# Kernel tuning notes

Measured on AMD Instinct MI355X. Metric: run time of the kernel, lower is better.

Reference implementation:

```python
import jax
import jax.numpy as jnp
from jax import lax

D_MODEL = 1024
BATCH = 2
SEQ = 8192
DEPTH = 4
DEC_BATCH = 32
DEC_SEQ = 1
PAST_LEN = 8192

N_HEADS = 8
HEAD_DIM = 64
D_ATTN = N_HEADS * HEAD_DIM
D_POOL = D_MODEL - D_ATTN
POOL_WINDOWS = (2, 4, 8, 16)
N_POOL_GROUPS = len(POOL_WINDOWS)
POOL_GROUP_DIM = D_POOL // N_POOL_GROUPS
POOL_BUF = max(POOL_WINDOWS) - 1
DILATION_PATTERNS = ((128, 1), (512, 4), (2048, 16))
MAX_WINDOW = max(w for w, _ in DILATION_PATTERNS)
BLOCK = 128
D_IN = 3 * D_ATTN + D_POOL
D_FF = 4 * D_MODEL
D_PLE = 256
EPS = 1e-6
NEG_INF = -1e30
ATTN_SCALE = HEAD_DIM ** -0.5


def rmsnorm(x, g):
    xf = x.astype(jnp.float32)
    y = xf * lax.rsqrt(jnp.mean(xf * xf, axis=-1, keepdims=True) + EPS)
    return (y * g.astype(jnp.float32)).astype(x.dtype)


def _project(xn, w_in):
    B, T, _ = xn.shape
    proj = xn @ w_in
    q = proj[..., :D_ATTN].reshape(B, T, N_HEADS, HEAD_DIM)
    k = proj[..., D_ATTN:2 * D_ATTN].reshape(B, T, N_HEADS, HEAD_DIM)
    v = proj[..., 2 * D_ATTN:3 * D_ATTN].reshape(B, T, N_HEADS, HEAD_DIM)
    u = proj[..., 3 * D_ATTN:]
    return q, k, v, u


def _dilated_attn_prompt(q, k, v, window, dil):
    B, S, H, E = q.shape
    span = window // dil
    lc = -(-S // (dil * BLOCK)) * BLOCK
    nb = lc // BLOCK
    pad = lc * dil - S

    def to_classes(t):
        t = jnp.pad(t, ((0, 0), (0, pad), (0, 0), (0, 0)))
        t = t.reshape(B, lc, dil, H, E).transpose(0, 2, 3, 1, 4)
        return t.reshape(B, dil, H, nb, BLOCK, E)

    def with_prev(t):
        prev = jnp.pad(t, ((0, 0), (0, 0), (0, 0), (1, 0), (0, 0), (0, 0)))[:, :, :, :nb]
        return jnp.concatenate([prev, t], axis=4)

    qb = to_classes(q)
    kb = with_prev(to_classes(k))
    vb = with_prev(to_classes(v))
    s = jnp.einsum('bdhnqe,bdhnke->bdhnqk', qb, kb).astype(jnp.float32) * ATTN_SCALE
    qi = jnp.arange(BLOCK)[:, None]
    kj = jnp.arange(2 * BLOCK)[None, :] - BLOCK
    rel = qi - kj
    key_idx = jnp.arange(nb)[:, None, None] * BLOCK + kj[None]
    mask = (rel >= 0) & (rel <= span) & (key_idx >= 0)
    s = jnp.where(mask, s, NEG_INF)
    m = jnp.max(s, axis=-1, keepdims=True)
    p = jnp.exp(s - m)
    den = jnp.sum(p, axis=-1)
    o = jnp.einsum('bdhnqk,bdhnke->bdhnqe', p, vb.astype(jnp.float32)) / den[..., None]
    lse = m[..., 0] + jnp.log(den)
    o = o.reshape(B, dil, H, lc, E).transpose(0, 3, 1, 2, 4).reshape(B, lc * dil, H, E)[:, :S]
    lse = lse.reshape(B, dil, H, lc).transpose(0, 3, 1, 2).reshape(B, lc * dil, H)[:, :S]
    return o, lse


def _dilated_attn_sample(q, k_ext, v_ext, window, dil):
    T = q.shape[1]
    n_hist = k_ext.shape[1] - T
    span = window // dil
    idx = (n_hist + jnp.arange(T))[:, None] - dil * jnp.arange(span + 1)[None, :]
    valid = idx >= 0
    idx = jnp.maximum(idx, 0)
    kg = k_ext[:, idx]
    vg = v_ext[:, idx]
    s = jnp.einsum('bthe,btkhe->bthk', q, kg).astype(jnp.float32) * ATTN_SCALE
    s = jnp.where(valid[None, :, None, :], s, NEG_INF)
    m = jnp.max(s, axis=-1, keepdims=True)
    p = jnp.exp(s - m)
    den = jnp.sum(p, axis=-1)
    o = jnp.einsum('bthk,btkhe->bthe', p, vg.astype(jnp.float32)) / den[..., None]
    lse = m[..., 0] + jnp.log(den)
    return o, lse


def _pool_mix(u_ext, n_new, pool_w, pool_scale):
    B, R, _ = u_ext.shape
    uf = u_ext.astype(jnp.float32)
    cs = jnp.pad(jnp.cumsum(uf, axis=1), ((0, 0), (1, 0), (0, 0)))
    rows = jnp.arange(R - n_new, R)
    cur = uf[:, R - n_new:]
    groups = []
    for g, w in enumerate(POOL_WINDOWS):
        sl = slice(g * POOL_GROUP_DIM, (g + 1) * POOL_GROUP_DIM)
        lo = jnp.maximum(rows + 1 - w, 0)
        cnt = (rows + 1 - lo).astype(jnp.float32)
        mean = (cs[:, rows + 1, sl] - cs[:, lo, sl]) / cnt[None, :, None]
        groups.append(mean - cur[..., sl])
    z = jnp.stack(groups, axis=2)
    y = jnp.einsum('bngc,gcd->bngd', z, pool_w.astype(jnp.float32))
    y = y.reshape(B, n_new, D_POOL) * pool_scale.astype(jnp.float32)
    return y.astype(u_ext.dtype)


def _mixer_out(outs, lses, pooled, w_out):
    wts = jax.nn.softmax(jnp.stack(lses, axis=0), axis=0)
    attn = jnp.einsum('gbth,gbthe->bthe', wts, jnp.stack(outs, axis=0))
    B, T = attn.shape[:2]
    attn = attn.reshape(B, T, D_ATTN).astype(pooled.dtype)
    return jnp.concatenate([attn, pooled], axis=-1) @ w_out


def _mlp(h, g, w_up, w_down):
    a = jax.nn.relu(rmsnorm(h, g) @ w_up)
    return (a * a) @ w_down


def _ple(h, p, g, w_gate, w_ple):
    gate = jax.nn.sigmoid(rmsnorm(h, g) @ w_gate)
    return (p @ w_ple) * gate


def setup_inputs(seed: int = 0) -> dict:
    key = jax.random.key(seed)
    ks = jax.random.split(key, 20)
    nrm = jax.random.normal
    w_buf = min(MAX_WINDOW, PAST_LEN)
    return {
        'x_prompt': nrm(ks[0], (BATCH, SEQ, D_MODEL), jnp.float32),
        'x_sample': nrm(ks[1], (DEC_BATCH, DEC_SEQ, D_MODEL), jnp.float32),
        'cache_attn_kv': nrm(ks[2], (DEPTH, DEC_BATCH, w_buf, 2, N_HEADS, HEAD_DIM), jnp.float32),
        'state_pool': nrm(ks[3], (DEPTH, DEC_BATCH, POOL_BUF, D_POOL), jnp.float32),
        'p_prompt': nrm(ks[4], (DEPTH, BATCH, SEQ, D_PLE), jnp.float32),
        'p_sample': nrm(ks[5], (DEPTH, DEC_BATCH, DEC_SEQ, D_PLE), jnp.float32),
        'norm_attn_g': 1.0 + 0.05 * nrm(ks[6], (DEPTH, D_MODEL), jnp.float32),
        'w_in': nrm(ks[7], (DEPTH, D_MODEL, D_IN), jnp.float32) * D_MODEL ** -0.5,
        'pool_w': nrm(ks[8], (DEPTH, N_POOL_GROUPS, POOL_GROUP_DIM, POOL_GROUP_DIM), jnp.float32) * POOL_GROUP_DIM ** -0.5,
        'pool_scale': 1.0 + 0.1 * nrm(ks[9], (DEPTH, D_POOL), jnp.float32),
        'w_out': nrm(ks[10], (DEPTH, D_MODEL, D_MODEL), jnp.float32) * D_MODEL ** -0.5,
        'norm_mlp_g': 1.0 + 0.05 * nrm(ks[11], (DEPTH, D_MODEL), jnp.float32),
        'w_up': nrm(ks[12], (DEPTH, D_MODEL, D_FF), jnp.float32) * D_MODEL ** -0.5,
        'w_down': nrm(ks[13], (DEPTH, D_FF, D_MODEL), jnp.float32) * D_FF ** -0.5,
        'ple_norm_g': 1.0 + 0.05 * nrm(ks[14], (DEPTH, D_MODEL), jnp.float32),
        'w_ple_gate': nrm(ks[15], (DEPTH, D_MODEL, D_MODEL), jnp.float32) * D_MODEL ** -0.5,
        'w_ple': nrm(ks[16], (DEPTH, D_PLE, D_MODEL), jnp.float32) * D_PLE ** -0.5,
        'final_norm_g': 1.0 + 0.05 * nrm(ks[17], (D_MODEL,), jnp.float32),
    }


def reference(x_prompt, x_sample, cache_attn_kv, state_pool, p_prompt, p_sample,
              norm_attn_g, w_in, pool_w, pool_scale, w_out, norm_mlp_g, w_up, w_down,
              ple_norm_g, w_ple_gate, w_ple, final_norm_g):
    hp = x_prompt
    hs = x_sample
    S = x_prompt.shape[1]
    T = x_sample.shape[1]
    kv_keep = min(MAX_WINDOW, S)
    kv_p_list, kv_s_list, pool_p_list, pool_s_list = [], [], [], []
    for i in range(DEPTH):
        q, k, v, u = _project(rmsnorm(hp, norm_attn_g[i]), w_in[i])
        outs, lses = [], []
        for window, dil in DILATION_PATTERNS:
            o, l = _dilated_attn_prompt(q, k, v, window, dil)
            outs.append(o)
            lses.append(l)
        pooled = _pool_mix(u, S, pool_w[i], pool_scale[i])
        hp = hp + _mixer_out(outs, lses, pooled, w_out[i])
        hp = hp + _mlp(hp, norm_mlp_g[i], w_up[i], w_down[i])
        hp = hp + _ple(hp, p_prompt[i], ple_norm_g[i], w_ple_gate[i], w_ple[i])
        kv_p_list.append(jnp.stack([k, v], axis=2)[:, S - kv_keep:])
        pool_p_list.append(u[:, S - POOL_BUF:])

        q, k, v, u = _project(rmsnorm(hs, norm_attn_g[i]), w_in[i])
        kv_c = cache_attn_kv[i].astype(k.dtype)
        k_ext = jnp.concatenate([kv_c[:, :, 0], k], axis=1)
        v_ext = jnp.concatenate([kv_c[:, :, 1], v], axis=1)
        outs, lses = [], []
        for window, dil in DILATION_PATTERNS:
            o, l = _dilated_attn_sample(q, k_ext, v_ext, window, dil)
            outs.append(o)
            lses.append(l)
        u_ext = jnp.concatenate([state_pool[i].astype(u.dtype), u], axis=1)
        pooled = _pool_mix(u_ext, T, pool_w[i], pool_scale[i])
        hs = hs + _mixer_out(outs, lses, pooled, w_out[i])
        hs = hs + _mlp(hs, norm_mlp_g[i], w_up[i], w_down[i])
        hs = hs + _ple(hs, p_sample[i], ple_norm_g[i], w_ple_gate[i], w_ple[i])
        kv_s_list.append(jnp.stack([k, v], axis=2))
        pool_s_list.append(u_ext[:, -POOL_BUF:])

    y_prompt = rmsnorm(hp, final_norm_g)
    y_sample = rmsnorm(hs, final_norm_g)
    kv_prompt = jnp.stack(kv_p_list, axis=0)
    kv_sample = jnp.stack(kv_s_list, axis=0)
    pool_prompt = jnp.stack(pool_p_list, axis=0)
    pool_sample = jnp.stack(pool_s_list, axis=0)
    return (y_prompt, y_sample, kv_prompt, kv_sample, pool_prompt, pool_sample)
```

## Files before the change

kernel.hip:

```cpp
#include <hip/hip_runtime.h>
#include <cstdio>
#include <cstdint>
#ifndef MK_SPLIT
#define MK_SPLIT 0
#endif
constexpr int NWAVES = 8;

constexpr int NL = 4, NB = 2, SEQ = 8192, M = NB * SEQ, D = 1024, DIN = 2048, DFF = 4096, DPLE = 256, SB = 32, WBUF = 2048, PBUF = 15, DP = 512;
constexpr float QSCALE = 0.125f * 1.4426950408889634f;
constexpr int N_PHASES = 2 + 6 * NL;
constexpr size_t O_YP = 0, O_YS = (size_t)M * D, O_KVP = O_YS + (size_t)SB * D, O_KVS = O_KVP + (size_t)NL * NB * WBUF * 1024, O_PP = O_KVS + (size_t)NL * SB * 1024,
                 O_PS = O_PP + (size_t)NL * NB * PBUF * DP, O_END = O_PS + (size_t)NL * SB * PBUF * DP;
static_assert(O_END == 34762752, "d_out size");

constexpr size_t MiB = 1u << 20, KiB = 1u << 10;
constexpr size_t WS_CTL = 0, CTL_ZERO_BYTES = 1 * MiB;
constexpr size_t WS_W = 2 * MiB, W_LAYER = 25 * MiB;
constexpr size_t W_IN = 0, W_OUT = 4 * MiB, W_UP = 6 * MiB, W_DN = 14 * MiB, W_GT = 22 * MiB, W_PL = 24 * MiB;
constexpr size_t WS_HB0 = 104 * MiB, WS_HB1 = 136 * MiB;
constexpr size_t WS_H = 168 * MiB;
constexpr size_t WS_QKVU = 232 * MiB;
constexpr size_t WS_AO = 296 * MiB;
constexpr size_t WS_ACT = 328 * MiB;
constexpr size_t WS_PE = 456 * MiB;
// ... 245 lines not shown
#pragma unroll
                for (int n = 0; n < 2; ++n) acc[a][b][m][n] = (f32x4){0.f, 0.f, 0.f, 0.f};
    bf16x8 At[4][2], B0[2][2], B1[2][2];
    const char* cA = (const char*)g.A + (size_t)cur.pm * tstep; const char* cB = (const char*)g.Bt + (size_t)cur.pn * tstep;
    S.a_ready(cur);
    if constexpr (SP2) {
        PG8_STAGE(PG8_SB(0, 0), cB, voffB); PG8_STAGE(PG8_SB(0, 1), cB + hstep, voffB); PG8_STAGE(PG8_SA(0, 0), cA, voffA); PG8_STAGE(PG8_SA(0, 1), cA + hstep, voffA);
        if (wr == 1) PG8_BAR;
        PG8_WAIT_V(2); PG8_BAR;
        PG8_STAGE(PG8_SB(1, 0), cB + kstep, voffB); PG8_STAGE(PG8_SA(1, 0), cA + kstep, voffA); PG8_STAGE(PG8_SB(1, 1), cB + hstep + kstep, voffB);
        PG8_WAIT_V(6); PG8_BAR;
    } else {
        PG8_STAGE(PG8_SB(0, 0), cB, voffB); PG8_STAGE(PG8_SA(0, 0), cA, voffA); PG8_STAGE(PG8_SB(0, 1), cB + hstep, voffB); PG8_STAGE(PG8_SA(0, 1), cA + hstep, voffA);
        if (wr == 1) PG8_BAR;
        PG8_WAIT_V(4); PG8_BAR;
        PG8_STAGE(PG8_SB(1, 0), cB + kstep, voffB); PG8_STAGE(PG8_SA(1, 0), cA + kstep, voffA); PG8_STAGE(PG8_SB(1, 1), cB + hstep + kstep, voffB);
        PG8_WAIT_V(6); PG8_BAR;
    }
    for (;;) {
        const bool has_next = S.next(ui + 1, nxt);
        const char* nA = has_next ? (const char*)g.A + (size_t)nxt.pm * tstep : cA; const char* nB = has_next ? (const char*)g.Bt + (size_t)nxt.pn * tstep : cB;
        for (int t = 0; t < nt; t += 2) {
            const bool last = (t == nt - 2);
            const char* a1 = cA + (size_t)(t + 1) * kstep;
            const char* a2 = last ? nA : cA + (size_t)(t + 2) * kstep; const char* b2 = last ? nB : cB + (size_t)(t + 2) * kstep;
            const char* a3 = a2 + kstep; const char* b3 = b2 + kstep;
            if (last && has_next) S.a_ready(nxt);
            if constexpr (SP2) {
            PG8_LDB(B0, 0, 0); PG8_LDB(B1, 0, 1); PG8_SCHED; PG8_LDA(At, 0, 0); PG8_STAGE(PG8_SA(1, 1), a1 + hstep, voffA);
            PG8_WAIT_V(8); PG8_WAIT_L(0); PG8_BAR; PG8_MMA(0, 0, At, B0); PG8_MMA(0, 1, At, B1); PG8_BAR; PG8_SCHED;
            PG8_LDA(At, 0, 1); PG8_STAGE(PG8_SB(0, 0), b2, voffB); PG8_STAGE(PG8_SB(0, 1), b2 + hstep, voffB); PG8_STAGE(PG8_SA(0, 0), a2, voffA);
            PG8_WAIT_V(8); PG8_WAIT_L(0); PG8_BAR; PG8_MMA(1, 0, At, B0); PG8_MMA(1, 1, At, B1); PG8_BAR; PG8_SCHED;
            PG8_LDB(B0, 1, 0); PG8_LDB(B1, 1, 1); PG8_SCHED; PG8_LDA(At, 1, 0); PG8_STAGE(PG8_SA(0, 1), a2 + hstep, voffA);
            PG8_WAIT_V(8); PG8_WAIT_L(0); PG8_BAR; PG8_MMA(0, 0, At, B0); PG8_MMA(0, 1, At, B1); PG8_BAR; PG8_SCHED;
            PG8_LDA(At, 1, 1); PG8_STAGE(PG8_SB(1, 0), b3, voffB); PG8_STAGE(PG8_SB(1, 1), b3 + hstep, voffB); PG8_STAGE(PG8_SA(1, 0), a3, voffA);
            PG8_WAIT_V(8); PG8_WAIT_L(0); PG8_BAR; PG8_MMA(1, 0, At, B0); PG8_MMA(1, 1, At, B1); PG8_BAR; PG8_SCHED;
            } else {
            PG8_LDB(B0, 0, 0); PG8_SCHED; PG8_LDA(At, 0, 0); PG8_STAGE(PG8_SA(1, 1), a1 + hstep, voffA);
            PG8_WAIT_L(8); PG8_BAR; PG8_WAIT_L(0); PG8_MMA(0, 0, At, B0); PG8_BAR; PG8_SCHED;
            PG8_LDB(B1, 0, 1); PG8_STAGE(PG8_SB(0, 0), b2, voffB);
            PG8_BAR; PG8_WAIT_L(0); PG8_MMA(0, 1, At, B1); PG8_BAR;
            PG8_LDA(At, 0, 1); PG8_STAGE(PG8_SA(0, 0), a2, voffA);
            PG8_BAR; PG8_WAIT_L(0); PG8_MMA(1, 0, At, B0); PG8_BAR; PG8_SCHED;
            PG8_STAGE(PG8_SB(0, 1), b2 + hstep, voffB);
            PG8_WAIT_V(6); PG8_BAR; PG8_MMA(1, 1, At, B1); PG8_BAR;
            PG8_LDB(B0, 1, 0); PG8_SCHED; PG8_LDA(At, 1, 0); PG8_STAGE(PG8_SA(0, 1), a2 + hstep, voffA);
            PG8_WAIT_L(8); PG8_BAR; PG8_WAIT_L(0); PG8_MMA(0, 0, At, B0); PG8_BAR; PG8_SCHED;
            PG8_LDB(B1, 1, 1); PG8_STAGE(PG8_SB(1, 0), b3, voffB);
            PG8_BAR; PG8_WAIT_L(0); PG8_MMA(0, 1, At, B1); PG8_BAR;
            PG8_LDA(At, 1, 1); PG8_STAGE(PG8_SA(1, 0), a3, voffA);
            PG8_BAR; PG8_WAIT_L(0); PG8_MMA(1, 0, At, B0); PG8_BAR; PG8_SCHED;
            PG8_STAGE(PG8_SB(1, 1), b3 + hstep, voffB);
            PG8_WAIT_V(6); PG8_BAR; PG8_MMA(1, 1, At, B1); PG8_BAR;
            }
        }
        if constexpr (ALIGN_EPI) { if (wr == 0) PG8_BAR; }
        if constexpr (!Epi::AFTER_DRAIN) { E(acc, cur, wr, wc, fr, fq); S.done(cur); }
        if (!has_next) break;
#pragma unroll
        for (int a = 0; a < 2; ++a)
#pragma unroll
            for (int b = 0; b < 2; ++b)
#pragma unroll
                for (int m = 0; m < 4; ++m)
#pragma unroll
                    for (int n = 0; n < 2; ++n) acc[a][b][m][n] = (f32x4){0.f, 0.f, 0.f, 0.f};
        cur = nxt; cA = nA; cB = nB; ++ui;
        if constexpr (ALIGN_EPI) { if (wr == 1) PG8_BAR; }
    }
    PG8_WAIT_V(0);
    if constexpr (!ALIGN_EPI) { if (wr == 0) PG8_BAR; }
    PG8_BAR;
    if constexpr (Epi::AFTER_DRAIN) { E.fused(acc, cur, wr, wc, fr, fq, lds, wid, lane); S.done(cur); }
#undef PG8_SA
#undef PG8_SB
#undef PG8_STAGE
#undef PG8_LDA
#undef PG8_LDB
#undef PG8_MMA
#undef PG8_WAIT_V
#undef PG8_WAIT_L
#undef PG8_BAR
#undef PG8_SCHED
}
}
#define XB_TMO      128
#define XB_XCNT(j)  (256  + 64 * (j))
#define XB_XSUB(j)  (1280 + 64 * (j))
#define XB_XGEN(j)  (2304 + 64 * (j))
#define XB_TOP      3328
#define XB_TOPGEN   3392
#define XCD_BAR_WORDS 3456
#define XB_SPIN_CAP (1u << 18)

__device__ __forceinline__ unsigned xb_ld(unsigned* p)              { return __hip_atomic_load(p, __ATOMIC_RELAXED, __HIP_MEMORY_SCOPE_AGENT); }
__device__ __forceinline__ unsigned xb_add(unsigned* p, unsigned v) { return __hip_atomic_fetch_add(p, v, __ATOMIC_RELAXED, __HIP_MEMORY_SCOPE_AGENT); }
__device__ __forceinline__ unsigned xb_xcc_id() { return (unsigned)__builtin_amdgcn_s_getreg((3 << 11) | 20) & 0xFu; }
#define XB_SPIN(cond, bar) do { unsigned _sp = 0; while (cond) { __builtin_amdgcn_s_sleep(1); \
    if ((++_sp & 255u) == 0u) { if (xb_ld(&(bar)[XB_TMO])) break; if (_sp > XB_SPIN_CAP) { atomicAdd(&(bar)[XB_TMO], 1u); break; } } } } while (0)

struct XcdBarrier {
    unsigned* bar; unsigned x;
    volatile LAS unsigned* st;
};

__device__ __forceinline__ XcdBarrier xcd_barrier_post(unsigned* bar, volatile LAS unsigned* st) {
    XcdBarrier b; b.bar = bar; b.x = xb_xcc_id(); b.st = st;
    if (threadIdx.x == 0) (void)xb_add(&bar[XB_XCNT(b.x)], 1u);
    return b;
}
__device__ __forceinline__ void xcd_barrier_complete(unsigned* bar, unsigned x, unsigned& nloc, unsigned& nx) {
    const unsigned G = gridDim.x * gridDim.y * gridDim.z;
    unsigned sum, cnt, mine, sp = 0u;
    for (;;) {
        sum = 0u; cnt = 0u; mine = 0u;
#pragma unroll
        for (unsigned j = 0; j < 16; ++j) { const unsigned c = xb_ld(&bar[XB_XCNT(j)]); sum += c; cnt += (c > 0u) ? 1u : 0u; mine = (j == x) ? c : mine; }
        if (sum == G) break;
        __builtin_amdgcn_s_sleep(1);
        if ((++sp & 255u) == 0u) { if (xb_ld(&bar[XB_TMO])) break; if (sp > XB_SPIN_CAP) { atomicAdd(&bar[XB_TMO], 1u); break; } }
    }
    nloc = mine > 0u ? mine : 1u; nx = cnt > 0u ? cnt : 1u;
}

__device__ __forceinline__ void xcd_barrier(const XcdBarrier& b) {
    asm volatile("s_waitcnt vmcnt(0)" ::: "memory");
    __syncthreads();
    if (threadIdx.x == 0) {
        unsigned* bar = b.bar;
        __builtin_amdgcn_s_waitcnt(0);
        unsigned nloc = b.st[0], nx = b.st[1];
        if (nloc == 0u) { xcd_barrier_complete(bar, b.x, nloc, nx); b.st[0] = nloc; b.st[1] = nx; }
        const unsigned old = xb_add(&bar[XB_XSUB(b.x)], 1u);
        const unsigned gen = old / nloc;
        if (old + 1u == (gen + 1u) * nloc) {
            __builtin_amdgcn_fence(__ATOMIC_RELEASE, "agent");
            asm volatile("s_waitcnt vmcnt(0)" ::: "memory");
            const unsigned og = xb_add(&bar[XB_TOP], 1u);
            const unsigned tg = og / nx;
            if (og + 1u == (tg + 1u) * nx) xb_add(&bar[XB_TOPGEN], 1u);
            else XB_SPIN(xb_ld(&bar[XB_TOPGEN]) == tg, bar);
            __builtin_amdgcn_fence(__ATOMIC_ACQUIRE, "agent");
            xb_add(&bar[XB_XGEN(b.x)], 1u);
            asm volatile("s_waitcnt vmcnt(0)" ::: "memory");
        } else {
            XB_SPIN(xb_ld(&bar[XB_XGEN(b.x)]) == gen, bar);
            __builtin_amdgcn_fence(__ATOMIC_ACQUIRE, "agent");
            asm volatile("s_waitcnt vmcnt(0)" ::: "memory");
        }
    }
    __syncthreads();
}

__device__ __forceinline__ void tr_item(const float* __restrict__ W, int N, const float* __restrict__ g, bf16* __restrict__ WT, int ldk, int item, int lane) {
    const int nblk = N >> 6, kb = item / nblk, nb = item - kb * nblk, k0 = kb << 6, n = (nb << 6) + lane;
    const float* src = W + (size_t)k0 * N + n;
    float v[64];
#pragma unroll
    for (int i = 0; i < 64; ++i) v[i] = src[(size_t)i * N];
    if (g) {
#pragma unroll
        for (int i = 0; i < 64; ++i) v[i] *= g[k0 + i];
    }
    v4u* dst = (v4u*)(WT + (size_t)n * ldk + k0);
#pragma unroll
    for (int j = 0; j < 8; ++j) { v4u o; o.x = pk2(v[8 * j], v[8 * j + 1]); o.y = pk2(v[8 * j + 2], v[8 * j + 3]); o.z = pk2(v[8 * j + 4], v[8 * j + 5]); o.w = pk2(v[8 * j + 6], v[8 * j + 7]); dst[j] = o; }
}
__device__ __forceinline__ void fold_item(const float* __restrict__ pw, const float* __restrict__ scale, const float* __restrict__ wout, bf16* __restrict__ WT, LAS float* scr, int item, int lane) {
    const int kb = item >> 4, nb = item & 15, kp0 = kb << 5, g = kp0 >> 7, c0 = kp0 & 127, n = (nb << 6) + lane;
    const f32x4* psrc = (const f32x4*)(pw + (size_t)(g * 128 + c0) * 128);
#pragma unroll
    for (int i = 0; i < 16; ++i) *(LAS f32x4*)(scr + (i * 64 + lane) * 4) = psrc[i * 64 + lane];
    LDS_WAIT(); asm volatile("" ::: "memory");
    const float* wsrc = wout + (size_t)(512 + g * 128) * 1024 + n;
    const float* ssrc = scale + g * 128;
    float acc[32];
#pragma unroll
    for (int i = 0; i < 32; ++i) acc[i] = 0.f;
    for (int d4 = 0; d4 < 32; ++d4) {
        const f32x4 s4 = *(const f32x4*)(ssrc + 4 * d4);
        const float v0 = wsrc[(size_t)(4 * d4 + 0) * 1024] * s4[0], v1 = wsrc[(size_t)(4 * d4 + 1) * 1024] * s4[1], v2 = wsrc[(size_t)(4 * d4 + 2) * 1024] * s4[2], v3 = wsrc[(size_t)(4 * d4 + 3) * 1024] * s4[3];
#pragma unroll
        for (int i = 0; i < 32; ++i) { const f32x4 p = *(const LAS f32x4*)(scr + i * 128 + 4 * d4); acc[i] += (p[0] * v0 + p[1] * v1) + (p[2] * v2 + p[3] * v3); }
    }
    v4u* dst = (v4u*)(WT + (size_t)n * 1024 + 512 + kp0);
#pragma unroll
    for (int j = 0; j < 4; ++j) { v4u o; o.x = pk2(acc[8 * j], acc[8 * j + 1]); o.y = pk2(acc[8 * j + 2], acc[8 * j + 3]); o.z = pk2(acc[8 * j + 4], acc[8 * j + 5]); o.w = pk2(acc[8 * j + 6], acc[8 * j + 7]); dst[j] = o; }
    LDS_WAIT(); asm volatile("" ::: "memory");
}
__device__ __forceinline__ void xrow_item(const float* __restrict__ xrow, bf16* __restrict__ orow, float* __restrict__ ssrow, int nss, float* __restrict__ copy, int lane) {
    const f32x4* xr = (const f32x4*)xrow + lane;
    f32x4 v[4]; float s = 0.f;
#pragma unroll
    for (int j = 0; j < 4; ++j) { v[j] = xr[64 * j]; s += (v[j][0] * v[j][0] + v[j][1] * v[j][1]) + (v[j][2] * v[j][2] + v[j][3] * v[j][3]); }
    s = wave_sum(s);
    v2u* o8 = (v2u*)orow + lane;
#pragma unroll
    for (int j = 0; j < 4; ++j) { v2u o; o.x = pk2(v[j][0], v[j][1]); o.y = pk2(v[j][2], v[j][3]); o8[64 * j] = o; }
    if (copy) {
#pragma unroll
        for (int j = 0; j < 4; ++j) ((f32x4*)copy + lane)[64 * j] = v[j];
    }
    if (lane < nss) ssrow[lane] = (lane == 0) ? s : 0.f;
}
__device__ __forceinline__ void cvt_item(const float* __restrict__ src, bf16* __restrict__ dst, int item, int lane) {
    const size_t idx = (size_t)item * 512 + lane * 8;
    const f32x4 a = *(const f32x4*)(src + idx), b = *(const f32x4*)(src + idx + 4);
    v4u o; o.x = pk2(a[0], a[1]); o.y = pk2(a[2], a[3]); o.z = pk2(b[0], b[1]); o.w = pk2(b[2], b[3]);
    *(v4u*)(dst + idx) = o;
}
__device__ __forceinline__ void final_row(const float* __restrict__ hrow, float rstd, const float* __restrict__ gf, float* __restrict__ yrow, int lane) {
#pragma unroll
    for (int j = 0; j < 4; ++j) { const f32x4 v = ((const f32x4*)hrow + lane)[64 * j], gg = ((const f32x4*)gf + lane)[64 * j]; ((f32x4*)yrow + lane)[64 * j] = v * rstd * gg; }
}

__device__ __forceinline__ void final_row_bf(const bf16* __restrict__ hrow, float rstd, const float* __restrict__ gf, float* __restrict__ yrow, int lane) {
#pragma unroll
    for (int j = 0; j < 2; ++j) { const v4u x = ((const v4u*)hrow + lane)[64 * j]; const f32x4 g0 = ((const f32x4*)gf)[(64 * j + lane) * 2], g1 = ((const f32x4*)gf)[(64 * j + lane) * 2 + 1];
        f32x4 a = {bflo(x.x), bfhi(x.x), bflo(x.y), bfhi(x.y)}, b = {bflo(x.z), bfhi(x.z), bflo(x.w), bfhi(x.w)};
        ((f32x4*)yrow)[(64 * j + lane) * 2] = a * rstd * g0; ((f32x4*)yrow)[(64 * j + lane) * 2 + 1] = b * rstd * g1; }
}

__device__ __forceinline__ int crow(int i, int hi) { return (i & 3) + 8 * (i >> 2) + 4 * hi; }
__device__ __forceinline__ s16x4 vtr(LAS unsigned char* p) { typedef short v4i16_t __attribute__((ext_vector_type(4))); return __builtin_bit_cast(s16x4, __builtin_amdgcn_ds_read_tr16_b64_v4i16((LAS v4i16_t*)p)); }
__device__ __forceinline__ unsigned cvtpk(float lo, float hi) { typedef float f2 __attribute__((ext_vector_type(2))); typedef __bf16 b2 __attribute__((ext_vector_type(2))); f2 v = {lo, hi}; b2 b = __builtin_convertvector(v, b2); return __builtin_bit_cast(unsigned, b); }
__device__ __forceinline__ void attn_tile(const bf16* __restrict__ X  , int h, int dsh, int r, int c0, LAS unsigned char* vst  ,
                                          bf16* __restrict__ OP  , float* __restrict__ LS  , int lane) {
    const int r32 = lane & 31, hi = lane >> 5;
    const int nskip = (c0 < 128) ? ((128 - c0) >> 5) : 0;
    const float NEG = -1e30f;
    bf16x8 qf[4];
    { const bf16* qp = X + (size_t)(((c0 + r32) << dsh) + r) * 2048 + h * 64 + 8 * hi;
#pragma unroll
      for (int ds = 0; ds < 4; ++ds) qf[ds] = *(const bf16x8*)(qp + 16 * ds); }
    f32x16 s[5];
#pragma unroll
    for (int blk = 0; blk < 5; ++blk) {
        if (blk >= nskip) {
            const int kc = c0 - 128 + 32 * blk + r32;
            const bf16* kp = X + (size_t)((kc << dsh) + r) * 2048 + 512 + h * 64 + 8 * hi;
            f32x16 a;
#pragma unroll
            for (int i = 0; i < 16; ++i) a[i] = 0.f;
#pragma unroll
            for (int ds = 0; ds < 4; ++ds) a = __builtin_amdgcn_mfma_f32_32x32x16_bf16(*(const bf16x8*)(kp + 16 * ds), qf[ds], a, 0, 0, 0);
            s[blk] = a;
        } else {
#pragma unroll
            for (int i = 0; i < 16; ++i) s[blk][i] = NEG;
        }
    }
#pragma unroll
    for (int i = 0; i < 16; ++i) { const int kr = crow(i, hi); if (kr < r32) s[0][i] = NEG; if (kr > r32) s[4][i] = NEG; }
    float m = s[4][0];
#pragma unroll
    for (int blk = 0; blk < 5; ++blk)
#pragma unroll
        for (int i = 0; i < 16; ++i) m = fmaxf(m, s[blk][i]);
    m = fmaxf(m, __shfl_xor(m, 32));
    float l = 0.f;
#pragma unroll
    for (int blk = 0; blk < 5; ++blk)
#pragma unroll
        for (int i = 0; i < 16; ++i) { const float p = __builtin_amdgcn_exp2f(s[blk][i] - m); s[blk][i] = p; l += p; }
    l += __shfl_xor(l, 32);
    f32x16 o[2];
#pragma unroll
    for (int i = 0; i < 16; ++i) { o[0][i] = 0.f; o[1][i] = 0.f; }
    const int vrow8 = (lane >> 2) & 7, vc = (lane & 3) + 4 * (lane >> 5);
    const int vb = (4 * hi + ((lane & 15) >> 2)) * 64 + ((lane >> 4) & 1) * 32 + (lane & 3) * 8;
#pragma unroll
    for (int blk = 0; blk < 5; ++blk) {
        if (blk >= nskip) {
            LAS unsigned char* buf = vst + (blk & 1) * 4096;
            const int kb = c0 - 128 + 32 * blk;
            v4u vv[4];
#pragma unroll
            for (int i = 0; i < 4; ++i) { const int kc = kb + 8 * i + vrow8; vv[i] = *(const v4u*)(X + (size_t)((kc << dsh) + r) * 2048 + 1024 + h * 64 + 8 * vc); }
#pragma unroll
            for (int i = 0; i < 4; ++i) *(LAS v4u*)(buf + i * 1024 + lane * 16) = vv[i];
            LDS_WAIT(); asm volatile("" ::: "memory");
#pragma unroll
            for (int s2 = 0; s2 < 2; ++s2) {
                v4u pw; pw.x = cvtpk(s[blk][8 * s2 + 0], s[blk][8 * s2 + 1]); pw.y = cvtpk(s[blk][8 * s2 + 2], s[blk][8 * s2 + 3]); pw.z = cvtpk(s[blk][8 * s2 + 4], s[blk][8 * s2 + 5]); pw.w = cvtpk(s[blk][8 * s2 + 6], s[blk][8 * s2 + 7]);
                const bf16x8 pf = __builtin_bit_cast(bf16x8, pw);
#pragma unroll
                for (int d0 = 0; d0 < 2; ++d0) {
                    const s16x4 a = vtr(buf + vb + (2 * s2) * 1024 + d0 * 512), b = vtr(buf + vb + (2 * s2 + 1) * 1024 + d0 * 512);
                    const bf16x8 vf = (bf16x8){a[0], a[1], a[2], a[3], b[0], b[1], b[2], b[3]};
                    o[d0] = __builtin_amdgcn_mfma_f32_32x32x16_bf16(vf, pf, o[d0], 0, 0, 0);
                }
            }
            LDS_WAIT(); asm volatile("" ::: "memory");
        }
    }
    const float inv = 1.0f / l;
    const int tq = ((c0 + r32) << dsh) + r;
    bf16* op = OP + (size_t)tq * 512 + h * 64 + 4 * hi;
#pragma unroll
    for (int d0 = 0; d0 < 2; ++d0)
#pragma unroll
        for (int gq = 0; gq < 4; ++gq) { v2u w; w.x = cvtpk(o[d0][4 * gq] * inv, o[d0][4 * gq + 1] * inv); w.y = cvtpk(o[d0][4 * gq + 2] * inv, o[d0][4 * gq + 3] * inv); *(v2u*)(op + 32 * d0 + 8 * gq) = w; }
    if (hi == 0) LS[(size_t)tq * 8 + h] = m + __builtin_amdgcn_logf(l);
}
__device__ __forceinline__ void merge_z_unit(const bf16* __restrict__ QKVU, const bf16* __restrict__ OPART, const float* __restrict__ LSE, bf16* __restrict__ AO, int b, int h, int T0, int tid) {
    const int ch = tid & 7, tg = tid >> 3;
    const int w = 2 << (h >> 1);
    const size_t rowb = (size_t)b * SEQ;
    const bf16* ub = QKVU + rowb * 2048 + 1536 + h * 64 + 8 * ch;
    float sacc[8];
#pragma unroll
    for (int e = 0; e < 8; ++e) sacc[e] = 0.f;
    const int tfirst = T0 + 8 * tg;
    for (int j = 1; j < w; ++j) { const int tt = tfirst - j; if (tt >= 0) { const v4u x = *(const v4u*)(ub + (size_t)tt * 2048);
        sacc[0] += bflo(x.x); sacc[1] += bfhi(x.x); sacc[2] += bflo(x.y); sacc[3] += bfhi(x.y); sacc[4] += bflo(x.z); sacc[5] += bfhi(x.z); sacc[6] += bflo(x.w); sacc[7] += bfhi(x.w); } }
#pragma unroll 1
    for (int i = 0; i < 8; ++i) {
        const int t = tfirst + i; const size_t row = rowb + t;
        const float l0 = LSE[((size_t)0 * M + row) * 8 + h], l1 = LSE[((size_t)1 * M + row) * 8 + h], l2 = LSE[((size_t)2 * M + row) * 8 + h];
        const float mx = fmaxf(l0, fmaxf(l1, l2));
        float w0 = __builtin_amdgcn_exp2f(l0 - mx), w1 = __builtin_amdgcn_exp2f(l1 - mx), w2 = __builtin_amdgcn_exp2f(l2 - mx);
        const float inv = 1.0f / (w0 + w1 + w2); w0 *= inv; w1 *= inv; w2 *= inv;
        const v4u a0 = *(const v4u*)(OPART + ((size_t)0 * M + row) * 512 + h * 64 + 8 * ch), a1 = *(const v4u*)(OPART + ((size_t)1 * M + row) * 512 + h * 64 + 8 * ch), a2 = *(const v4u*)(OPART + ((size_t)2 * M + row) * 512 + h * 64 + 8 * ch);
        v4u oa;
        oa.x = pk2(w0 * bflo(a0.x) + w1 * bflo(a1.x) + w2 * bflo(a2.x), w0 * bfhi(a0.x) + w1 * bfhi(a1.x) + w2 * bfhi(a2.x));
        oa.y = pk2(w0 * bflo(a0.y) + w1 * bflo(a1.y) + w2 * bflo(a2.y), w0 * bfhi(a0.y) + w1 * bfhi(a1.y) + w2 * bfhi(a2.y));
        oa.z = pk2(w0 * bflo(a0.z) + w1 * bflo(a1.z) + w2 * bflo(a2.z), w0 * bfhi(a0.z) + w1 * bfhi(a1.z) + w2 * bfhi(a2.z));
        oa.w = pk2(w0 * bflo(a0.w) + w1 * bflo(a1.w) + w2 * bflo(a2.w), w0 * bfhi(a0.w) + w1 * bfhi(a1.w) + w2 * bfhi(a2.w));
        *(v4u*)(AO + row * 1024 + h * 64 + 8 * ch) = oa;
        const v4u x = *(const v4u*)(ub + (size_t)t * 2048);
        float u8[8] = {bflo(x.x), bfhi(x.x), bflo(x.y), bfhi(x.y), bflo(x.z), bfhi(x.z), bflo(x.w), bfhi(x.w)};
#pragma unroll
        for (int e = 0; e < 8; ++e) sacc[e] += u8[e];
        const float rc = 1.0f / (float)((t + 1 < w) ? (t + 1) : w);
        v4u oz; oz.x = pk2(sacc[0] * rc - u8[0], sacc[1] * rc - u8[1]); oz.y = pk2(sacc[2] * rc - u8[2], sacc[3] * rc - u8[3]); oz.z = pk2(sacc[4] * rc - u8[4], sacc[5] * rc - u8[5]); oz.w = pk2(sacc[6] * rc - u8[6], sacc[7] * rc - u8[7]);
        *(v4u*)(AO + row * 1024 + 512 + h * 64 + 8 * ch) = oz;
        const int td = t + 1 - w;
        if (td >= 0) { const v4u y = *(const v4u*)(ub + (size_t)td * 2048);
            sacc[0] -= bflo(y.x); sacc[1] -= bfhi(y.x); sacc[2] -= bflo(y.y); sacc[3] -= bfhi(y.y); sacc[4] -= bflo(y.z); sacc[5] -= bfhi(y.z); sacc[6] -= bflo(y.w); sacc[7] -= bfhi(y.w); }
    }
}

__device__ __forceinline__ void sample_attn_unit(const float* __restrict__ ckv  , const float* __restrict__ spool  ,
                                                 const float* __restrict__ QS, const float* __restrict__ kvnew  , float* __restrict__ psout  ,
                                                 bf16* __restrict__ AOS, int bs, int h, LAS float* red, int wave, int lane, int tid) {
    const int ks = lane >> 4, d4 = lane & 15;
    const f32x4 q4 = *(const f32x4*)(QS + bs * 512 + h * 64 + 4 * d4);
    const float* cb = ckv + (size_t)bs * 2048 * 1024 + h * 64 + 4 * d4;
    const float* nk = kvnew + bs * 1024 + h * 64 + 4 * d4;
    float sc[13]; f32x4 vv[13];
#pragma unroll
    for (int i = 0; i < 13; ++i) {
        const int idx = wave * 52 + i * 4 + ks; const bool valid = idx < 387;
        const int g = (idx >= 258) ? 2 : ((idx >= 129) ? 1 : 0), j = idx - g * 129;
        const float* kp = (valid && j > 0) ? (cb + (size_t)(2048 - (j << (2 * g))) * 1024) : nk;
        const f32x4 k4 = *(const f32x4*)kp; vv[i] = *(const f32x4*)(kp + 512);
        float d = (q4[0] * k4[0] + q4[1] * k4[1]) + (q4[2] * k4[2] + q4[3] * k4[3]);
        d += __shfl_xor(d, 1); d += __shfl_xor(d, 2); d += __shfl_xor(d, 4); d += __shfl_xor(d, 8);
        sc[i] = valid ? d : -1e30f;
    }
    float m = sc[0];
#pragma unroll
// ... 122 lines not shown
                    if (col < 512) *(f32x4*)((float*)(ws + WS_SMP + SMP_QS) + row * 512 + col) = v * QSCALE;
                    else if (col < 1536) *(f32x4*)(outp + O_KVS + (size_t)l * SB * 1024 + row * 1024 + (col - 512)) = v;
                    else *(f32x4*)(outp + O_PS + (size_t)l * SB * PBUF * DP + (size_t)(row * 15 + 14) * 512 + (col - 1536)) = v;
                    __syncthreads();
                }
            }
            unsigned char* ws = KWS();
            pg8::Gemm g{(const bf16*)(ws + ((l & 1) ? WS_HB1 : WS_HB0)), (const bf16*)(ws + WS_W + l * W_LAYER + W_IN), M, DIN, D}; pg8::StaticOrder S; S.init(M, DIN, G, bx);
            pg8::EpiProj E{l};
            for (int rep = 0; rep < REP_P1; ++rep)
            pg8::gemm_phase<pg8::EpiProj, pg8::StaticOrder, true, true>(lds + RING_OFF, g, S, E, wave);
            SEAM(pb + 0);
        }
        if (IN(pb + 1)) {
            PH_TID();
            { unsigned char* ws = KWS(); float* outp = KOUT();
              const float* cache_kv = KIN(2) + (size_t)l * SB * 2048 * 1024; const float* state_pool = KIN(3) + (size_t)l * SB * PBUF * DP;
              for (int rep = 0; rep < REP_P2S; ++rep)
              for (int su = bx; su < SB * 8; su += G)
                sample_attn_unit(cache_kv, state_pool, (const float*)(ws + WS_SMP + SMP_QS), outp + O_KVS + (size_t)l * SB * 1024, outp + O_PS + (size_t)l * SB * PBUF * DP, (bf16*)(ws + WS_SMP + SMP_AOS), su >> 3, su & 7, red0, wave, lane, tid); }
            { unsigned char* ws = KWS();
              const bf16* QKVU = (const bf16*)(ws + WS_QKVU); bf16* OPART = (bf16*)(ws + WS_OPART); float* LSE = (float*)(ws + WS_LSE);
              for (int rep = 0; rep < REP_P2; ++rep)
              for (int uid = bx; uid < 256; uid += G) {
                const int h = uid & 7, bc = uid >> 3, b = bc >> 4, T0 = (bc & 15) * 512;
                const bf16* X = QKVU + (size_t)b * SEQ * 2048;
                LAS unsigned char* vst = lds + RING_OFF + 8192 + wave * 8192;
                for (int tile = wave; tile < 48; tile += 8) {
                    const int gp = tile >> 4, idx = tile & 15;
                    int dsh, r, c0;
                    if (gp == 0) { dsh = 0; r = 0; c0 = T0 + 32 * idx; }
                    else if (gp == 1) { dsh = 2; r = idx & 3; c0 = (T0 >> 2) + 32 * (idx >> 2); }
                    else { dsh = 4; r = idx; c0 = T0 >> 4; }
                    attn_tile(X, h, dsh, r, c0, vst, OPART + ((size_t)gp * M + (size_t)b * SEQ) * 512, LSE + ((size_t)gp * M + (size_t)b * SEQ) * 8, lane);
                }
                VM_WAIT(); __syncthreads();
                merge_z_unit(QKVU, OPART, LSE, (bf16*)(ws + WS_AO), b, h, T0, tid);
              } }
            SEAM(pb + 1);
        }
        if (IN(pb + 2)) {
            PH_TID();
            if (bx < D / 64) {
                unsigned char* ws = KWS();
                float* HS = (float*)(ws + WS_SMP + SMP_HS); bf16* hsbx = (bf16*)(ws + WS_SMP + ((l & 1) ? SMP_HSB1 : SMP_HSB0));
                for (int t = bx; t < D / 64; t += G) {
                    const f32x4 s = sg_tile<D>((const bf16*)(ws + WS_SMP + SMP_AOS), (const bf16*)(ws + WS_W + l * W_LAYER + W_OUT), t * 64, red0, wave, lane, tid);
                    const int row = tid >> 4, col = t * 64 + (tid & 15) * 4;
                    const f32x4 o = *(const f32x4*)(HS + row * D + col) + s;
                    *(f32x4*)(HS + row * D + col) = o; v2u w; w.x = pk2(o[0], o[1]); w.y = pk2(o[2], o[3]); *(v2u*)(hsbx + row * D + col) = w;
                    sss_put((float*)(ws + WS_SMP + SMP_SSS) + 512, row, t, o, tid);
                    __syncthreads();
                }
            }
            unsigned char* ws = KWS();
            pg8::Gemm g{(const bf16*)(ws + WS_AO), (const bf16*)(ws + WS_W + l * W_LAYER + W_OUT), M, D, D}; pg8::StaticOrder S; S.init(M, D, G, bx);
            for (int rep = 0; rep < REP_P3; ++rep) {
            pg8::EpiRes E{l, 0, rep < REP_P3 - 1};
            pg8::gemm_phase<pg8::EpiRes, pg8::StaticOrder, false, true>(lds + RING_OFF, g, S, E, wave); }
            SEAM(pb + 2);
        }
        if (IN(pb + 3)) {
            PH_TID();
            for (int rep = 0; rep < REP_S4; ++rep)
            if (bx < DFF / 64) {
                unsigned char* ws = KWS();
                bf16* ACTS = (bf16*)(ws + WS_SMP + SMP_ACTS);
                for (int t = bx; t < DFF / 64; t += G) {
                    const f32x4 s = sg_tile<D>((const bf16*)(ws + WS_SMP + ((l & 1) ? SMP_HSB1 : SMP_HSB0)), (const bf16*)(ws + WS_W + l * W_LAYER + W_UP), t * 64, red0, wave, lane, tid) * srstd((const float*)(ws + WS_SMP + SMP_SSS) + 512, tid >> 4);
                    const int row = tid >> 4, col = t * 64 + (tid & 15) * 4;
                    const float a0 = fmaxf(s[0], 0.f), a1 = fmaxf(s[1], 0.f), a2 = fmaxf(s[2], 0.f), a3 = fmaxf(s[3], 0.f);
                    v2u w; w.x = pk2(a0 * a0, a1 * a1); w.y = pk2(a2 * a2, a3 * a3); *(v2u*)(ACTS + row * DFF + col) = w;
                    __syncthreads();
                }
            }
            unsigned char* ws = KWS();
            pg8::Gemm g{(const bf16*)(ws + ((l & 1) ? WS_HB1 : WS_HB0)), (const bf16*)(ws + WS_W + l * W_LAYER + W_UP), M, DFF, D}; pg8::StaticOrder S; S.init(M, DFF, G, bx);
            pg8::EpiUp E{l};
            for (int rep = 0; rep < REP_P4; ++rep)
            pg8::gemm_phase<pg8::EpiUp, pg8::StaticOrder, true, true>(lds + RING_OFF, g, S, E, wave);
            SEAM(pb + 3);
        }
        if (IN(pb + 4)) {
            PH_TID();
            if (bx < D / 64) {
                unsigned char* ws = KWS();
                float* HS = (float*)(ws + WS_SMP + SMP_HS); bf16* hsbx = (bf16*)(ws + WS_SMP + ((l & 1) ? SMP_HSB1 : SMP_HSB0));
                for (int t = bx; t < D / 64; t += G) {
                    const f32x4 s = sg_tile<DFF>((const bf16*)(ws + WS_SMP + SMP_ACTS), (const bf16*)(ws + WS_W + l * W_LAYER + W_DN), t * 64, red0, wave, lane, tid);
                    const int row = tid >> 4, col = t * 64 + (tid & 15) * 4;
                    const f32x4 o = *(const f32x4*)(HS + row * D + col) + s;
                    *(f32x4*)(HS + row * D + col) = o; v2u w; w.x = pk2(o[0], o[1]); w.y = pk2(o[2], o[3]); *(v2u*)(hsbx + row * D + col) = w;
                    sss_put((float*)(ws + WS_SMP + SMP_SSS) + 1024, row, t, o, tid);
                    __syncthreads();
                }
            }
            unsigned char* ws = KWS();
            pg8::Gemm g{(const bf16*)(ws + WS_ACT), (const bf16*)(ws + WS_W + l * W_LAYER + W_DN), M, D, DFF}; pg8::StaticOrder S; S.init(M, D, G, bx);
            for (int rep = 0; rep < REP_P5; ++rep) {
            pg8::EpiRes E{l, 1, rep < REP_P5 - 1};
            pg8::gemm_phase<pg8::EpiRes, pg8::StaticOrder, false, true>(lds + RING_OFF, g, S, E, wave); }
            SEAM(pb + 4);
        }
        if (IN(pb + 5)) {
            PH_TID();
            if (bx < D / 64) {
                unsigned char* ws = KWS();
                float* HS = (float*)(ws + WS_SMP + SMP_HS); bf16* hsby = (bf16*)(ws + WS_SMP + ((l & 1) ? SMP_HSB0 : SMP_HSB1));
                for (int t = bx; t < D / 64; t += G) {
                    const f32x4 gt = sg_tile<D>((const bf16*)(ws + WS_SMP + ((l & 1) ? SMP_HSB1 : SMP_HSB0)), (const bf16*)(ws + WS_W + l * W_LAYER + W_GT), t * 64, red0, wave, lane, tid) * (srstd((const float*)(ws + WS_SMP + SMP_SSS) + 1024, tid >> 4) * -1.4426950408889634f);
                    const f32x4 pe = sg_tile<DPLE>((const bf16*)(ws + WS_SMP + SMP_PSB) + (size_t)l * SB * DPLE, (const bf16*)(ws + WS_W + l * W_LAYER + W_PL), t * 64, red1, wave, lane, tid);
                    const int row = tid >> 4, col = t * 64 + (tid & 15) * 4;
                    f32x4 o = *(const f32x4*)(HS + row * D + col);
#pragma unroll
                    for (int e = 0; e < 4; ++e) o[e] += pe[e] * __builtin_amdgcn_rcpf(1.0f + __builtin_amdgcn_exp2f(gt[e]));
                    *(f32x4*)(HS + row * D + col) = o; v2u w; w.x = pk2(o[0], o[1]); w.y = pk2(o[2], o[3]); *(v2u*)(hsby + row * D + col) = w;
                    sss_put((float*)(ws + WS_SMP + SMP_SSS), row, t, o, tid);
                    __syncthreads();
                }
            }
            { unsigned char* ws = KWS();
              pg8::Gemm g{(const bf16*)(ws + WS_PB) + (size_t)l * M * DPLE, (const bf16*)(ws + WS_W + l * W_LAYER + W_PL), M, D, DPLE}; pg8::StaticOrder S; S.init(M, D, G, bx);
              pg8::EpiPlain E{D};
              for (int rep = 0; rep < REP_PE; ++rep)
              pg8::gemm_phase<pg8::EpiPlain, pg8::StaticOrder, false, true>(lds + RING_OFF, g, S, E, wave); }
            { unsigned char* ws = KWS();
              pg8::Gemm g{(const bf16*)(ws + ((l & 1) ? WS_HB1 : WS_HB0)), (const bf16*)(ws + WS_W + l * W_LAYER + W_GT), M, D, D}; pg8::StaticOrder S; S.init(M, D, G, bx);
              for (int rep = 0; rep < REP_P6; ++rep) {
              pg8::EpiGate E{l, rep < REP_P6 - 1};
              pg8::gemm_phase<pg8::EpiGate, pg8::StaticOrder, false, true>(lds + RING_OFF, g, S, E, wave); } }
            SEAM(pb + 5);
        }
}
__global__ void __launch_bounds__(NWAVES * 64, 2) fwd(Args args) {
    extern __shared__ __attribute__((aligned(16))) unsigned char lds_raw[];
    LAS unsigned char* lds = (LAS unsigned char*)lds_raw;
    volatile LAS unsigned* MISC = (volatile LAS unsigned*)(lds + MISC_OFF);
    const int tid0 = threadIdx.x, wave = __builtin_amdgcn_readfirstlane(tid0 >> 6);
    const int G = gridDim.x, bx = blockIdx.x;
    for (int u = tid0; u < (LDS_BYTES - LDSCTL_OFF) / 4; u += NWAVES * 64) ((LAS unsigned*)(lds + LDSCTL_OFF))[u] = 0u;
    __syncthreads();
    const int lo = args.ph_lo, hi = args.ph_hi;
    XcdBarrier bar; bar.bar = nullptr; bar.x = 0; bar.st = MISC + 8;
    if (hi - lo > 1) bar = xcd_barrier_post((unsigned*)(KWS() + WS_CTL) + CW_BAR, MISC + 8);
    LAS float* red0 = (LAS float*)(lds + RING_OFF); LAS float* red1 = (LAS float*)(lds + RING_OFF + 65536);

    if (IN(0)) {
            PH_TID();
        for (int rep = 0; rep < REP_P0; ++rep) {
        const int vcu = (G % 8 == 0) ? (bx % 8) * (G / 8) + bx / 8 : bx;
        const int gw = vcu * NWAVES + wave, NGW = G * NWAVES;
        unsigned char* ws = KWS();
        LAS float* scr = (LAS float*)(lds + RING_OFF + wave * 16384);
        constexpr int I_FOLD = 256, I_IN = 512, I_OUT = 128, I_UP = 1024, I_DN = 1024, I_GT = 256, I_PL = 64, I_REST = I_IN + I_OUT + I_UP + I_DN + I_GT + I_PL;
        { const float* pool_w = KIN(8); const float* pool_scale = KIN(9); const float* w_out = KIN(10);
          for (int it = gw; it < NL * I_FOLD; it += NGW) { const int l = it / I_FOLD, r = it % I_FOLD;
            fold_item(pool_w + (size_t)l * 4 * 128 * 128, pool_scale + l * 512, w_out + (size_t)l * 1024 * 1024, (bf16*)(ws + WS_W + l * W_LAYER + W_OUT), scr, r, lane); } }
        for (int it = gw; it < NL * I_REST; it += NGW) { const int l = it / I_REST; int r = it % I_REST;
            unsigned char* wl = ws + WS_W + l * W_LAYER;
            const float* W; int N; const float* g; bf16* WT; int ldk;
            if (r < I_IN) { W = KIN(7) + (size_t)l * 1024 * 2048; N = 2048; g = KIN(6) + l * 1024; WT = (bf16*)(wl + W_IN); ldk = 1024; }
            else if ((r -= I_IN) < I_OUT) { W = KIN(10) + (size_t)l * 1024 * 1024; N = 1024; g = nullptr; WT = (bf16*)(wl + W_OUT); ldk = 1024; }
            else if ((r -= I_OUT) < I_UP) { W = KIN(12) + (size_t)l * 1024 * 4096; N = 4096; g = KIN(11) + l * 1024; WT = (bf16*)(wl + W_UP); ldk = 1024; }
            else if ((r -= I_UP) < I_DN) { W = KIN(13) + (size_t)l * 4096 * 1024; N = 1024; g = nullptr; WT = (bf16*)(wl + W_DN); ldk = 4096; }
            else if ((r -= I_DN) < I_GT) { W = KIN(15) + (size_t)l * 1024 * 1024; N = 1024; g = KIN(14) + l * 1024; WT = (bf16*)(wl + W_GT); ldk = 1024; }
            else { r -= I_GT; W = KIN(16) + (size_t)l * 256 * 1024; N = 1024; g = nullptr; WT = (bf16*)(wl + W_PL); ldk = 256; }
            tr_item(W, N, g, WT, ldk, r, lane); }
        { const float* x_prompt = KIN(0); bf16* HB0 = (bf16*)(ws + WS_HB0); float* SS_A = (float*)(ws + WS_SS);
          for (int m = gw; m < M; m += NGW) xrow_item(x_prompt + (size_t)m * D, HB0 + (size_t)m * D, SS_A + (size_t)m * 4, 4, nullptr, lane); }
        { const float* p_prompt = KIN(4); bf16* PB = (bf16*)(ws + WS_PB);
          for (int it = gw; it < NL * M * DPLE / 512; it += NGW) cvt_item(p_prompt, PB, it, lane); }
        { const float* x_sample = KIN(1); unsigned char* smp = ws + WS_SMP;
          for (int m = gw; m < SB; m += NGW) xrow_item(x_sample + (size_t)m * D, (bf16*)(smp + SMP_HSB0) + (size_t)m * D, (float*)(smp + SMP_SSS) + m * 16, 16, (float*)(smp + SMP_HS) + (size_t)m * D, lane);
          const float* p_sample = KIN(5);
          for (int it = gw; it < NL * SB * DPLE / 512; it += NGW) cvt_item(p_sample, (bf16*)(smp + SMP_PSB), it, lane); }
        }
        VM_WAIT(); __syncthreads();
        SEAM(0);
    }

    layer_phases<0>(lds, lo, hi, G, bx, wave, bar);
    layer_phases<1>(lds, lo, hi, G, bx, wave, bar);
    layer_phases<2>(lds, lo, hi, G, bx, wave, bar);
    layer_phases<3>(lds, lo, hi, G, bx, wave, bar);
    if (IN(N_PHASES - 1)) {
            PH_TID();
        const int gw = bx * NWAVES + wave, NGW = G * NWAVES;
        unsigned char* ws = KWS(); float* outp = KOUT(); const float* g_final = KIN(17);
        const bf16* HBF = (const bf16*)(ws + ((NL & 1) ? WS_HB1 : WS_HB0)); const float* SS_A = (const float*)(ws + WS_SS);
        for (int m = gw; m < M; m += NGW) final_row_bf(HBF + (size_t)m * D, pg8::row_rstd(SS_A, m), g_final, outp + O_YP + (size_t)m * D, lane);
        for (int m = gw; m < SB; m += NGW) final_row((const float*)(ws + WS_SMP + SMP_HS) + (size_t)m * D, srstd((const float*)(ws + WS_SMP + SMP_SSS), m), g_final, outp + O_YS + (size_t)m * D, lane);
    }
#undef IN
#undef SEAM
}

extern "C" void kernel_launch(void* const* d_in, const int* in_sizes, int n_in, void* d_out, int out_size, void* d_ws, size_t ws_size, hipStream_t stream) {
    static int grid = 0;
    if (grid == 0) {
        if (n_in != 18 || in_sizes[0] != M * D || (size_t)out_size != O_END || ws_size < WS_END) { fprintf(stderr, "kernel_launch: unexpected shapes (n_in %d, in0 %d, out %d, ws %zu); nothing launched\n", n_in, n_in > 0 ? in_sizes[0] : -1, out_size, ws_size); grid = -1; return; }
        int dev = 0, cus = 0, per_cu = 0;
        if (hipGetDevice(&dev) != hipSuccess || hipDeviceGetAttribute(&cus, hipDeviceAttributeMultiprocessorCount, dev) != hipSuccess) { fprintf(stderr, "kernel_launch: device query failed\n"); grid = -1; return; }
        if (hipFuncSetAttribute((const void*)fwd, hipFuncAttributeMaxDynamicSharedMemorySize, LDS_BYTES) != hipSuccess) { fprintf(stderr, "kernel_launch: hipFuncSetAttribute failed\n"); grid = -1; return; }
        if (hipOccupancyMaxActiveBlocksPerMultiprocessor(&per_cu, (const void*)fwd, NWAVES * 64, LDS_BYTES) != hipSuccess || per_cu < 1) fprintf(stderr, "kernel_launch: note: occupancy query reports %d workgroups per CU\n", per_cu);
        (void)hipGetLastError();
        grid = cus;
        if (grid != 256) fprintf(stderr, "kernel_launch: %d CUs: this kernel is built for a 256-CU device\n", grid);
    }
    if (grid < 0) return;
    if (hipMemsetAsync((char*)d_ws + WS_CTL, 0, CTL_ZERO_BYTES, stream) != hipSuccess) { fprintf(stderr, "kernel_launch: memset failed\n"); return; }
    Args a{};
    for (int i = 0; i < 18; ++i) a.in[i] = (const float*)d_in[i];
    a.out = (float*)d_out; a.ws = (unsigned char*)d_ws;
#if MK_SPLIT
    for (int p = 0; p < N_PHASES; ++p) { a.ph_lo = p; a.ph_hi = p + 1; hipLaunchKernelGGL(fwd, dim3(grid), dim3(NWAVES * 64), LDS_BYTES, stream, a); }
#else
    a.ph_lo = 0; a.ph_hi = N_PHASES;
    hipLaunchKernelGGL(fwd, dim3(grid), dim3(NWAVES * 64), LDS_BYTES, stream, a);
#endif
    const hipError_t le = hipPeekAtLastError();
    if (le != hipSuccess) fprintf(stderr, "kernel_launch: launch failed: %s\n", hipGetErrorName(le));
}
```

Measured before the change: 2.395 ms.

## Rework prologue weight transpose via LDS and batch row and PLE conversions

The weight transpose now handles 64x32 tiles. Each wave loads two coalesced rows per load into padded LDS, then writes 16-byte bf16 chunks, instead of doing 64 strided column loads per lane. Fold items go only to even waves, so odd waves move straight on to transpose work. Prompt row normalisation handles two rows per wave and PLE conversion handles four chunks per item, which puts more loads in flight. This targets the memory-bound setup phase, at the cost of extra LDS traffic and waits, and an uneven split of fold work between waves.

```diff
diff --git a/kernel.hip b/kernel.hip
--- a/kernel.hip
+++ b/kernel.hip
@@ -421,19 +421,25 @@
     __syncthreads();
 }
 
-__device__ __forceinline__ void tr_item(const float* __restrict__ W, int N, const float* __restrict__ g, bf16* __restrict__ WT, int ldk, int item, int lane) {
-    const int nblk = N >> 6, kb = item / nblk, nb = item - kb * nblk, k0 = kb << 6, n = (nb << 6) + lane;
-    const float* src = W + (size_t)k0 * N + n;
-    float v[64];
-#pragma unroll
-    for (int i = 0; i < 64; ++i) v[i] = src[(size_t)i * N];
+__device__ __forceinline__ void tr_item(const float* __restrict__ W, int N, const float* __restrict__ g, bf16* __restrict__ WT, int ldk, LAS float* scr, int item, int lane) {
+    const int nblk = N >> 5, kb = item / nblk, nb = item - kb * nblk, k0 = kb << 6, n0 = nb << 5;
+    const float* src = W + (size_t)(k0 + (lane >> 5)) * N + n0 + (lane & 31);
+    float v[32];
+#pragma unroll
+    for (int i = 0; i < 32; ++i) v[i] = src[(size_t)(2 * i) * N];
     if (g) {
 #pragma unroll
-        for (int i = 0; i < 64; ++i) v[i] *= g[k0 + i];
-    }
-    v4u* dst = (v4u*)(WT + (size_t)n * ldk + k0);
-#pragma unroll
-    for (int j = 0; j < 8; ++j) { v4u o; o.x = pk2(v[8 * j], v[8 * j + 1]); o.y = pk2(v[8 * j + 2], v[8 * j + 3]); o.z = pk2(v[8 * j + 4], v[8 * j + 5]); o.w = pk2(v[8 * j + 6], v[8 * j + 7]); dst[j] = o; }
+        for (int i = 0; i < 32; ++i) v[i] *= g[k0 + 2 * i + (lane >> 5)];
+    }
+#pragma unroll
+    for (int i = 0; i < 32; ++i) scr[(2 * i + (lane >> 5)) * 33 + (lane & 31)] = v[i];
+    LDS_WAIT(); asm volatile("" ::: "memory");
+    const int c = lane & 7;
+#pragma unroll
+    for (int j = 0; j < 4; ++j) { const int n = (lane >> 3) + 8 * j; const LAS float* s = scr + (8 * c) * 33 + n;
+        v4u o; o.x = pk2(s[0 * 33], s[1 * 33]); o.y = pk2(s[2 * 33], s[3 * 33]); o.z = pk2(s[4 * 33], s[5 * 33]); o.w = pk2(s[6 * 33], s[7 * 33]);
+        *(v4u*)(WT + (size_t)(n0 + n) * ldk + k0 + 8 * c) = o; }
+    LDS_WAIT(); asm volatile("" ::: "memory");
 }
 __device__ __forceinline__ void fold_item(const float* __restrict__ pw, const float* __restrict__ scale, const float* __restrict__ wout, bf16* __restrict__ WT, LAS float* scr, int item, int lane) {
     const int kb = item >> 4, nb = item & 15, kp0 = kb << 5, g = kp0 >> 7, c0 = kp0 & 127, n = (nb << 6) + lane;
@@ -472,11 +478,30 @@
     }
     if (lane < nss) ssrow[lane] = (lane == 0) ? s : 0.f;
 }
-__device__ __forceinline__ void cvt_item(const float* __restrict__ src, bf16* __restrict__ dst, int item, int lane) {
-    const size_t idx = (size_t)item * 512 + lane * 8;
-    const f32x4 a = *(const f32x4*)(src + idx), b = *(const f32x4*)(src + idx + 4);
-    v4u o; o.x = pk2(a[0], a[1]); o.y = pk2(a[2], a[3]); o.z = pk2(b[0], b[1]); o.w = pk2(b[2], b[3]);
-    *(v4u*)(dst + idx) = o;
+__device__ __forceinline__ void xrow2_item(const float* __restrict__ xrow, bf16* __restrict__ orow, float* __restrict__ ssrow, size_t dr, int lane) {
+    f32x4 v[2][4]; float s[2] = {0.f, 0.f};
+#pragma unroll
+    for (int r = 0; r < 2; ++r)
+#pragma unroll
+        for (int j = 0; j < 4; ++j) v[r][j] = ((const f32x4*)(xrow + r * dr * D) + lane)[64 * j];
+#pragma unroll
+    for (int r = 0; r < 2; ++r) {
+#pragma unroll
+        for (int j = 0; j < 4; ++j) s[r] += (v[r][j][0] * v[r][j][0] + v[r][j][1] * v[r][j][1]) + (v[r][j][2] * v[r][j][2] + v[r][j][3] * v[r][j][3]);
+        s[r] = wave_sum(s[r]);
+        v2u* o8 = (v2u*)(orow + r * dr * D) + lane;
+#pragma unroll
+        for (int j = 0; j < 4; ++j) { v2u o; o.x = pk2(v[r][j][0], v[r][j][1]); o.y = pk2(v[r][j][2], v[r][j][3]); o8[64 * j] = o; }
+        if (lane < 4) ssrow[r * dr * 4 + lane] = (lane == 0) ? s[r] : 0.f;
+    }
+}
+__device__ __forceinline__ void cvt_item4(const float* __restrict__ src, bf16* __restrict__ dst, int item, int lane) {
+    const size_t idx = (size_t)item * 2048 + lane * 8;
+    f32x4 a[4], b[4];
+#pragma unroll
+    for (int j = 0; j < 4; ++j) { a[j] = *(const f32x4*)(src + idx + 512 * j); b[j] = *(const f32x4*)(src + idx + 512 * j + 4); }
+#pragma unroll
+    for (int j = 0; j < 4; ++j) { v4u o; o.x = pk2(a[j][0], a[j][1]); o.y = pk2(a[j][2], a[j][3]); o.z = pk2(b[j][0], b[j][1]); o.w = pk2(b[j][2], b[j][3]); *(v4u*)(dst + idx + 512 * j) = o; }
 }
 __device__ __forceinline__ void final_row(const float* __restrict__ hrow, float rstd, const float* __restrict__ gf, float* __restrict__ yrow, int lane) {
 #pragma unroll
@@ -905,9 +930,9 @@
         const int gw = vcu * NWAVES + wave, NGW = G * NWAVES;
         unsigned char* ws = KWS();
         LAS float* scr = (LAS float*)(lds + RING_OFF + wave * 16384);
-        constexpr int I_FOLD = 256, I_IN = 512, I_OUT = 128, I_UP = 1024, I_DN = 1024, I_GT = 256, I_PL = 64, I_REST = I_IN + I_OUT + I_UP + I_DN + I_GT + I_PL;
+        constexpr int I_FOLD = 256, I_IN = 1024, I_OUT = 256, I_UP = 2048, I_DN = 2048, I_GT = 512, I_PL = 128, I_REST = I_IN + I_OUT + I_UP + I_DN + I_GT + I_PL;
         { const float* pool_w = KIN(8); const float* pool_scale = KIN(9); const float* w_out = KIN(10);
-          for (int it = gw; it < NL * I_FOLD; it += NGW) { const int l = it / I_FOLD, r = it % I_FOLD;
+          for (int it = (gw & 1) ? NL * I_FOLD : (gw >> 1); it < NL * I_FOLD; it += NGW / 2) { const int l = it / I_FOLD, r = it % I_FOLD;
             fold_item(pool_w + (size_t)l * 4 * 128 * 128, pool_scale + l * 512, w_out + (size_t)l * 1024 * 1024, (bf16*)(ws + WS_W + l * W_LAYER + W_OUT), scr, r, lane); } }
         for (int it = gw; it < NL * I_REST; it += NGW) { const int l = it / I_REST; int r = it % I_REST;
             unsigned char* wl = ws + WS_W + l * W_LAYER;
@@ -918,15 +943,15 @@
             else if ((r -= I_UP) < I_DN) { W = KIN(13) + (size_t)l * 4096 * 1024; N = 1024; g = nullptr; WT = (bf16*)(wl + W_DN); ldk = 4096; }
             else if ((r -= I_DN) < I_GT) { W = KIN(15) + (size_t)l * 1024 * 1024; N = 1024; g = KIN(14) + l * 1024; WT = (bf16*)(wl + W_GT); ldk = 1024; }
             else { r -= I_GT; W = KIN(16) + (size_t)l * 256 * 1024; N = 1024; g = nullptr; WT = (bf16*)(wl + W_PL); ldk = 256; }
-            tr_item(W, N, g, WT, ldk, r, lane); }
+            tr_item(W, N, g, WT, ldk, scr, r, lane); }
         { const float* x_prompt = KIN(0); bf16* HB0 = (bf16*)(ws + WS_HB0); float* SS_A = (float*)(ws + WS_SS);
-          for (int m = gw; m < M; m += NGW) xrow_item(x_prompt + (size_t)m * D, HB0 + (size_t)m * D, SS_A + (size_t)m * 4, 4, nullptr, lane); }
+          for (int m = gw; m < M; m += 2 * NGW) xrow2_item(x_prompt + (size_t)m * D, HB0 + (size_t)m * D, SS_A + (size_t)m * 4, (size_t)NGW, lane); }
         { const float* p_prompt = KIN(4); bf16* PB = (bf16*)(ws + WS_PB);
-          for (int it = gw; it < NL * M * DPLE / 512; it += NGW) cvt_item(p_prompt, PB, it, lane); }
+          for (int it = gw; it < NL * M * DPLE / 2048; it += NGW) cvt_item4(p_prompt, PB, it, lane); }
         { const float* x_sample = KIN(1); unsigned char* smp = ws + WS_SMP;
           for (int m = gw; m < SB; m += NGW) xrow_item(x_sample + (size_t)m * D, (bf16*)(smp + SMP_HSB0) + (size_t)m * D, (float*)(smp + SMP_SSS) + m * 16, 16, (float*)(smp + SMP_HS) + (size_t)m * D, lane);
           const float* p_sample = KIN(5);
-          for (int it = gw; it < NL * SB * DPLE / 512; it += NGW) cvt_item(p_sample, (bf16*)(smp + SMP_PSB), it, lane); }
+          for (int it = gw; it < NL * SB * DPLE / 2048; it += NGW) cvt_item4(p_sample, (bf16*)(smp + SMP_PSB), it, lane); }
         }
         VM_WAIT(); __syncthreads();
         SEAM(0);
```

New measurement: 2.348 ms. No clear change (-1.9%).
